# Performance work log

Measured on AMD Instinct MI355X. Metric: run time of the kernel, lower is better.

Reference implementation:

```python
"""One inference step of a conditioned hybrid decoder trunk (DEPTH layers, shared weights for two request groups).

Per layer (pre-RMSNorm, adaLN shift/scale/gate from a per-sequence conditioning vector c):
  x += 0.5 * gate1 * SwiGLU_1(mod(rms(x)))                     (macaron half-step FFN)
  x += gate2 * W_o( sum_b sigmoid(g_b) * Y_b )                  (parallel gated mixers)
      with ONE combined input projection feeding
      A: short gated conv  Y_A = W_A( B * conv3( C * xa ) )
      B: chunked gMLP      Y_B = W_B( u * (tril(W_s) v + b_s) ), chunks of 128, 8 head groups
      C: multi-scale pool  Y_C = scale * GroupLinear( trailing_mean_w(p) - p ), w in (2,4,8,16)
  x += 0.5 * gate3 * SwiGLU_2(mod(rms(x)))
final RMSNorm.

Inputs: x_prompt (BATCH, SEQ, D_MODEL), x_sample (DEC_BATCH, DEC_SEQ, D_MODEL),
  state_conv (DEPTH, DEC_BATCH, CONV_W-1, D_CONV), state_pool (DEPTH, DEC_BATCH, MAX_WIN-1, D_POOL),
  c_prompt (BATCH, D_MODEL), c_sample (DEC_BATCH, D_MODEL), then weights stacked over DEPTH.
Outputs (tuple):
  y_prompt            (BATCH, SEQ, D_MODEL)
  y_sample            (DEC_BATCH, DEC_SEQ, D_MODEL)
  new_conv_prompt     (DEPTH, BATCH, CONV_W-1, D_CONV)       last conv-input rows
  new_conv_sample     (DEPTH, DEC_BATCH, CONV_W-1, D_CONV)
  new_pool_prompt     (DEPTH, BATCH, MAX_WIN-1, D_POOL)      last pooling-input rows
  new_pool_sample     (DEPTH, DEC_BATCH, MAX_WIN-1, D_POOL)
  new_gmlp_v_sample   (DEPTH, DEC_BATCH, DEC_SEQ, D_GMLP)    normalised v rows of the open chunk
"""
import jax, jax.numpy as jnp
from jax import lax
import numpy as np

D_MODEL = 1024
BATCH = 8
SEQ = 2048
DEPTH = 4
DEC_BATCH = 128
DEC_SEQ = 8
PAST_LEN = 16384

D_CONV = D_MODEL // 2
CONV_W = 3
D_GMLP = D_MODEL // 2
G_HEADS = 8
G_HEAD_DIM = D_GMLP // G_HEADS
CHUNK = 128
D_POOL = D_MODEL // 2
POOL_WINDOWS = (2, 4, 8, 16)
POOL_GROUPS = len(POOL_WINDOWS)
POOL_GDIM = D_POOL // POOL_GROUPS
POOL_OUT_GDIM = D_MODEL // POOL_GROUPS
MAX_WIN = max(POOL_WINDOWS)
D_FF = 2816
N_SUB = 3
EPS = 1e-6
IN_SIZES = (D_CONV, D_CONV, D_CONV, D_GMLP, D_GMLP, D_POOL, D_MODEL, D_MODEL, D_MODEL)
IN_COLS = sum(IN_SIZES)
IN_SPLITS = tuple(int(s) for s in np.cumsum(IN_SIZES)[:-1])


def _rmsnorm(x, g):
    xf = x.astype(jnp.float32)
    y = xf * lax.rsqrt(jnp.mean(xf * xf, axis=-1, keepdims=True) + EPS)
    return (y * g.astype(jnp.float32)).astype(x.dtype)


def _layernorm(x, g):
    xf = x.astype(jnp.float32)
    mu = jnp.mean(xf, axis=-1, keepdims=True)
    var = jnp.mean(jnp.square(xf - mu), axis=-1, keepdims=True)
    return ((xf - mu) * lax.rsqrt(var + EPS) * g.astype(jnp.float32)).astype(x.dtype)


def _modulate(h, shift, scale):
    return h * (1 + scale[:, None, :]) + shift[:, None, :]


def _swiglu(h, w_gu, w_dn):
    a, b = jnp.split(h @ w_gu, 2, axis=-1)
    return (jax.nn.silu(a) * b) @ w_dn


def _short_conv(ext, conv_w, L):
    return sum(ext[:, k:k + L] * conv_w[k] for k in range(CONV_W))


def _spatial_gate(v, w_s, b_s):
    bsz, L, _ = v.shape
    w = w_s * jnp.tril(jnp.ones((CHUNK, CHUNK), w_s.dtype))
    bias = b_s.T
    if L < CHUNK:
        vh = v.reshape(bsz, L, G_HEADS, G_HEAD_DIM)
        out = jnp.einsum('hts,bshd->bthd', w[:, :L, :L], vh) + bias[None, :L, :, None]
        return out.reshape(bsz, L, D_GMLP)
    n = -(-L // CHUNK)
    vp = jnp.pad(v, ((0, 0), (0, n * CHUNK - L), (0, 0))).reshape(bsz, n, CHUNK, G_HEADS, G_HEAD_DIM)
    out = jnp.einsum('hts,bnshd->bnthd', w, vp) + bias[None, None, :, :, None]
    return out.reshape(bsz, n * CHUNK, D_GMLP)[:, :L]


def _multi_pool(ext, L, pos0):
    hist = ext.shape[1] - L
    ef = ext.astype(jnp.float32)
    cs = jnp.concatenate([jnp.zeros_like(ef[:, :1]), jnp.cumsum(ef, axis=1)], axis=1)
    pos = pos0 + jnp.arange(L, dtype=jnp.int32)
    outs = []
    for gi, w in enumerate(POOL_WINDOWS):
        cg = cs[:, :, gi * POOL_GDIM:(gi + 1) * POOL_GDIM]
        s = cg[:, hist + 1:hist + 1 + L] - cg[:, hist + 1 - w:hist + 1 - w + L]
        cnt = jnp.minimum(pos + 1, w).astype(jnp.float32)
        outs.append(s / cnt[None, :, None])
    return jnp.concatenate(outs, axis=-1).astype(ext.dtype)


def _mixer(h, hist_conv, hist_pool, pos0, w_in, conv_w, w_out_a, ln_g, w_s, b_s, w_out_b,
           pool_w, pool_scale, w_o):
    bsz, L, _ = h.shape
    xa, bg, cg, u, v, p, ga, gb, gc = jnp.split(h @ w_in, IN_SPLITS, axis=-1)
    ext_c = jnp.concatenate([hist_conv, cg * xa], axis=1)
    y_a = (bg * _short_conv(ext_c, conv_w, L)) @ w_out_a
    new_conv = ext_c[:, -(CONV_W - 1):]
    u = jax.nn.gelu(u, approximate=False)
    v = _layernorm(jax.nn.gelu(v, approximate=False), ln_g)
    y_b = (u * _spatial_gate(v, w_s, b_s)) @ w_out_b
    v_open = v[:, (L // CHUNK) * CHUNK:]
    ext_p = jnp.concatenate([hist_pool, p], axis=1)
    pooled = (_multi_pool(ext_p, L, pos0) - p).reshape(bsz, L, POOL_GROUPS, POOL_GDIM)
    y_c = jnp.einsum('blgc,gcd->blgd', pooled, pool_w).reshape(bsz, L, D_MODEL) * pool_scale
    new_pool = ext_p[:, -(MAX_WIN - 1):]
    merged = jax.nn.sigmoid(ga) * y_a + jax.nn.sigmoid(gb) * y_b + jax.nn.sigmoid(gc) * y_c
    return merged @ w_o, new_conv, new_pool, v_open


def _layer(x, c, hist_conv, hist_pool, pos0, norm_g, w_ada, b_ada, w1_gu, w1_dn, w2_gu, w2_dn,
           w_in, conv_w, w_out_a, ln_g, w_s, b_s, w_out_b, pool_w, pool_scale, w_o):
    bsz = x.shape[0]
    mod = (jax.nn.silu(c) @ w_ada + b_ada).reshape(bsz, N_SUB, 3, D_MODEL)
    h = _modulate(_rmsnorm(x, norm_g[0]), mod[:, 0, 0], mod[:, 0, 1])
    x = x + 0.5 * mod[:, 0, 2][:, None, :] * _swiglu(h, w1_gu, w1_dn)
    h = _modulate(_rmsnorm(x, norm_g[1]), mod[:, 1, 0], mod[:, 1, 1])
    m, new_conv, new_pool, v_open = _mixer(h, hist_conv, hist_pool, pos0, w_in, conv_w, w_out_a,
                                           ln_g, w_s, b_s, w_out_b, pool_w, pool_scale, w_o)
    x = x + mod[:, 1, 2][:, None, :] * m
    h = _modulate(_rmsnorm(x, norm_g[2]), mod[:, 2, 0], mod[:, 2, 1])
    x = x + 0.5 * mod[:, 2, 2][:, None, :] * _swiglu(h, w2_gu, w2_dn)
    return x, new_conv, new_pool, v_open


def setup_inputs(seed: int = 0) -> dict:
    key = jax.random.key(seed)
    ks = jax.random.split(key, 32)
    f32 = jnp.float32

    def nrm(k, shape, scale):
        return jax.random.normal(k, shape, f32) * scale

    return {
        'x_prompt': nrm(ks[0], (BATCH, SEQ, D_MODEL), 1.0),
        'x_sample': nrm(ks[1], (DEC_BATCH, DEC_SEQ, D_MODEL), 1.0),
        'state_conv': nrm(ks[2], (DEPTH, DEC_BATCH, CONV_W - 1, D_CONV), 1.0),
        'state_pool': nrm(ks[3], (DEPTH, DEC_BATCH, MAX_WIN - 1, D_POOL), 1.0),
        'c_prompt': nrm(ks[4], (BATCH, D_MODEL), 1.0),
        'c_sample': nrm(ks[5], (DEC_BATCH, D_MODEL), 1.0),
        'norm_g': 1.0 + nrm(ks[6], (DEPTH, N_SUB, D_MODEL), 0.05),
        'w_ada': nrm(ks[7], (DEPTH, D_MODEL, N_SUB * 3 * D_MODEL), 0.5 * D_MODEL ** -0.5),
        'b_ada': nrm(ks[8], (DEPTH, N_SUB * 3 * D_MODEL), 0.02),
        'w1_gu': nrm(ks[9], (DEPTH, D_MODEL, 2 * D_FF), D_MODEL ** -0.5),
        'w1_dn': nrm(ks[10], (DEPTH, D_FF, D_MODEL), D_FF ** -0.5),
        'w2_gu': nrm(ks[11], (DEPTH, D_MODEL, 2 * D_FF), D_MODEL ** -0.5),
        'w2_dn': nrm(ks[12], (DEPTH, D_FF, D_MODEL), D_FF ** -0.5),
        'w_in': nrm(ks[13], (DEPTH, D_MODEL, IN_COLS), D_MODEL ** -0.5),
        'conv_w': nrm(ks[14], (DEPTH, CONV_W, D_CONV), CONV_W ** -0.5),
        'w_out_a': nrm(ks[15], (DEPTH, D_CONV, D_MODEL), D_CONV ** -0.5),
        'ln_g': 1.0 + nrm(ks[16], (DEPTH, D_GMLP), 0.05),
        'w_s': nrm(ks[17], (DEPTH, G_HEADS, CHUNK, CHUNK), CHUNK ** -0.5),
        'b_s': 1.0 + nrm(ks[18], (DEPTH, G_HEADS, CHUNK), 0.1),
        'w_out_b': nrm(ks[19], (DEPTH, D_GMLP, D_MODEL), D_GMLP ** -0.5),
        'pool_w': nrm(ks[20], (DEPTH, POOL_GROUPS, POOL_GDIM, POOL_OUT_GDIM), POOL_GDIM ** -0.5),
        'pool_scale': 1.0 + nrm(ks[21], (DEPTH, D_MODEL), 0.1),
        'w_o': nrm(ks[22], (DEPTH, D_MODEL, D_MODEL), D_MODEL ** -0.5),
        'final_norm_g': 1.0 + nrm(ks[23], (D_MODEL,), 0.05),
    }


def reference(x_prompt, x_sample, state_conv, state_pool, c_prompt, c_sample, norm_g, w_ada, b_ada,
              w1_gu, w1_dn, w2_gu, w2_dn, w_in, conv_w, w_out_a, ln_g, w_s, b_s, w_out_b,
              pool_w, pool_scale, w_o, final_norm_g):
    xp, xs = x_prompt, x_sample
    bp = xp.shape[0]
    zero_conv = jnp.zeros((bp, CONV_W - 1, D_CONV), xp.dtype)
    zero_pool = jnp.zeros((bp, MAX_WIN - 1, D_POOL), xp.dtype)
    conv_p, conv_s, pool_p, pool_s, v_s = [], [], [], [], []
    for l in range(DEPTH):
        prm = (norm_g[l], w_ada[l], b_ada[l], w1_gu[l], w1_dn[l], w2_gu[l], w2_dn[l], w_in[l],
               conv_w[l], w_out_a[l], ln_g[l], w_s[l], b_s[l], w_out_b[l], pool_w[l],
               pool_scale[l], w_o[l])
        xp, ncp, npp, _ = _layer(xp, c_prompt, zero_conv, zero_pool, 0, *prm)
        xs, ncs, nps, vs = _layer(xs, c_sample, state_conv[l], state_pool[l], PAST_LEN, *prm)
        conv_p.append(ncp)
        pool_p.append(npp)
        conv_s.append(ncs)
        pool_s.append(nps)
        v_s.append(vs)
    y_prompt = _rmsnorm(xp, final_norm_g)
    y_sample = _rmsnorm(xs, final_norm_g)
    new_conv_prompt = jnp.stack(conv_p)
    new_conv_sample = jnp.stack(conv_s)
    new_pool_prompt = jnp.stack(pool_p)
    new_pool_sample = jnp.stack(pool_s)
    new_gmlp_v_sample = jnp.stack(v_s)
    return (y_prompt, y_sample, new_conv_prompt, new_conv_sample, new_pool_prompt, new_pool_sample, new_gmlp_v_sample)
```

## Files before the change

### kernel.hip

```cpp
#include <hip/hip_runtime.h>
#include <hip/hip_cooperative_groups.h>
#include <cstdio>
#include <cstdint>
namespace cg = cooperative_groups;

#define PROBE_PRE 0x0
#define PROBE_MASK 0x00
#ifndef ONE_LAUNCH
#define ONE_LAUNCH 1
#endif

#define GAS __attribute__((address_space(1)))
#define LAS __attribute__((address_space(3)))
typedef unsigned short bf16_t;
typedef short bf16x8 __attribute__((ext_vector_type(8)));
typedef float f32x4 __attribute__((ext_vector_type(4)));
typedef float f32x2 __attribute__((ext_vector_type(2)));
typedef unsigned u32x4 __attribute__((ext_vector_type(4)));
typedef unsigned u32x2 __attribute__((ext_vector_type(2)));

constexpr int D = 1024, TP = 16384, TS = 1024, T = TP + TS, NBATCH = 136, DEPTH = 4, DFF = 2816, NIN = 6144, NADA = 9216;
constexpr int NM = T / 256;
constexpr float EPS = 1e-6f;
constexpr size_t O_YP = 0, O_YS = 16777216, O_CP = 17825792, O_CS = 17858560, O_PP = 18382848, O_PS = 18628608, O_V = 22560768, O_END = 24657920;
// ... 36 lines not shown
__device__ __forceinline__ float bf_lo(unsigned u) { return __uint_as_float(u << 16); }
__device__ __forceinline__ float bf_hi(unsigned u) { return __uint_as_float(u & 0xffff0000u); }
__device__ __forceinline__ void unpack8(const u32x4 r, float (&v)[8]) { v[0] = bf_lo(r.x); v[1] = bf_hi(r.x); v[2] = bf_lo(r.y); v[3] = bf_hi(r.y); v[4] = bf_lo(r.z); v[5] = bf_hi(r.z); v[6] = bf_lo(r.w); v[7] = bf_hi(r.w); }
__device__ __forceinline__ u32x4 pack8(const float (&v)[8]) { u32x4 r; r.x = cvt_pk_bf16(v[0], v[1]); r.y = cvt_pk_bf16(v[2], v[3]); r.z = cvt_pk_bf16(v[4], v[5]); r.w = cvt_pk_bf16(v[6], v[7]); return r; }
__device__ __forceinline__ float fast_sigmoid(float x) { return __builtin_amdgcn_rcpf(1.0f + __builtin_amdgcn_exp2f(-1.44269504089f * x)); }
__device__ __forceinline__ float fast_silu(float x) { return x * fast_sigmoid(x); }
template <class Tp> __device__ __forceinline__ Tp* sel_ptr(bool c, Tp* a, Tp* b) { const unsigned long long ua = (unsigned long long)a, ub = (unsigned long long)b; return (Tp*)(ub ^ ((ua ^ ub) & (0ull - (unsigned long long)c))); }
__device__ __forceinline__ int row_batch(int r) { return r < TP ? (r >> 11) : 8 + ((r - TP) >> 3); }
__device__ __forceinline__ float wave_sum(float v, int lane) {
#pragma unroll
    for (int o = 1; o < 64; o <<= 1) v += __int_as_float(__builtin_amdgcn_ds_bpermute((lane ^ o) << 2, __float_as_int(v)));
    return v;
}
__device__ __forceinline__ f32x2 gelu_pk(f32x2 v) {
    const f32x2 av = __builtin_elementwise_abs(v), d = av * 0.2316418882f + 1.0f;
    f32x2 t; t.x = __builtin_amdgcn_rcpf(d.x); t.y = __builtin_amdgcn_rcpf(d.y);
    f32x2 q = t * 0.5307027145f + (-0.7265760135f); q = q * t + 0.7107068705f; q = q * t + (-0.142248368f); q = q * t + 0.127414796f; q = q * t;
    const f32x2 s = (v * v) * (-0.72134752044f);
    f32x2 e; e.x = __builtin_amdgcn_exp2f(s.x); e.y = __builtin_amdgcn_exp2f(s.y);
    const f32x2 m = v * (q * e), r = v - m;
    f32x2 o; o.x = v.x < 0.f ? m.x : r.x; o.y = v.y < 0.f ? m.y : r.y; return o;
}

namespace pg8 {
constexpr int BM = 256, BK = 64, HALF = 128, HTB = HALF * BK * 2, STAGE_BYTES = 8 * HTB, NXCD = 8, WGM = 8;
__host__ __device__ __forceinline__ int lds_byte(int r, int c) { const int st = (r >> 4) * 2 + (c >> 5), rr = r & 15, cc = c & 31, ob = rr * 64 + cc * 2; return st * 1024 + (ob ^ (((ob >> 9) & 1) << 5)); }
__host__ __device__ __forceinline__ void stage_rc(int b, int& R, int& C) { const int st = b / 1024, sb = b % 1024, swz = sb ^ (((sb >> 9) & 1) << 5); R = (st >> 1) * 16 + swz / 64; C = (st & 1) * 32 + (swz % 64) / 2; }
__host__ __device__ __forceinline__ int perm32(int rho) { const int n = rho >> 4, i = rho & 15; return 8 * (i >> 2) + 4 * n + (i & 3); }

struct Unit { int pm, pn, job; };
struct Gemm { const bf16_t* A; const bf16_t* Bt; int lda, ldb, K, a_pn_off; size_t a_pm_stride, b_pm_stride; };

struct StaticOrder {
    int pm0, nM, nN, nwg, Gp, v, skc, skr, i0, rend;
    __device__ void init(int pm0_, int nM_, int nN_, int G, int c, int cu_off, int cu_cnt, int skc_, int skr_, int i0_ = 0, int rend_ = 1 << 20) { pm0 = pm0_; nM = nM_; nN = nN_; nwg = nM * nN; Gp = cu_cnt; skc = skc_; skr = skr_; i0 = i0_; rend = rend_;
        int vv = c - cu_off; if (vv < 0) vv += G; v = vv < cu_cnt ? vv : -1; }
    __device__ void init(int nM_, int nN_, int G, int c) { init(0, nM_, nN_, G, c, 0, G, 0, 0); }
    __device__ bool next(int i, Unit& u) const {
        if (v < 0) return false;
        const int r0 = v < skc ? skr : 0, r = (r0 > i0 ? r0 : i0) + i;
        if (r >= rend) return false;
        const long L = r < skr ? (long)r * (Gp - skc) + (v - skc) : (long)skr * (Gp - skc) + (long)(r - skr) * Gp + v;
        if (L >= nwg) return false;
        int wgid = (int)L; { const int q = nwg / NXCD, r = nwg % NXCD, xcd = wgid % NXCD, off = wgid / NXCD; wgid = (xcd < r ? xcd * (q + 1) : r * (q + 1) + (xcd - r) * q) + off; }
        const int nig = WGM * nN, gid = wgid / nig, fm = gid * WGM, gsz = (nM - fm) < WGM ? (nM - fm) : WGM;
        u.pm = pm0 + fm + ((wgid % nig) % gsz); u.pn = (wgid % nig) / gsz; return true;
    }
    __device__ __forceinline__ void a_ready(const Unit&) const {}
    __device__ __forceinline__ void done(const Unit&) const {}
};

template <class Epi, class Sched>
__device__ __forceinline__ void gemm_phase(LAS unsigned char* lds, const Gemm g, const Sched& S, const Epi& E, const int tid) {
    const int wid = __builtin_amdgcn_readfirstlane(tid >> 6), lane = tid & 63, wr = wid >> 2, wc = wid & 3, fr = lane & 15, fq = lane >> 4;
    const int nt = g.K / BK;
    unsigned voffA[2], voffB[2];
#pragma unroll
    for (int i = 0; i < 2; ++i) { int R, C; stage_rc(tid * 16 + i * 8192, R, C); const int Rb = Epi::PERM ? ((R & ~31) + perm32(R & 31)) : R;
        voffA[i] = (unsigned)(R * g.lda + C) * 2u; voffB[i] = (unsigned)(Rb * g.ldb + C) * 2u; }
    const size_t kstep = (size_t)(BK * 2);
    const size_t hstepA = (size_t)HALF * g.lda * 2, hstepB = (size_t)HALF * g.ldb * 2;
    const size_t tstepB = 2 * hstepB;
    const size_t pnoffA = (size_t)g.a_pn_off * 2;
    const unsigned ldsw = (unsigned)wid * 1024u;
    const int aoff = lds_byte(wr * 64 + fr, fq * 8), boff = lds_byte(wc * 32 + fr, fq * 8);
#define PG8_SA(b, h) (((b) * 2 + (h)) * HTB)
#define PG8_SB(b, h) ((4 + (b) * 2 + (h)) * HTB)
#define PG8_STAGE(bufoff, gbase, voff) do { _Pragma("unroll") for (int _i = 0; _i < 2; ++_i) \
        __builtin_amdgcn_global_load_lds((const GAS unsigned*)((const char*)(gbase) + (voff)[_i]), (LAS unsigned*)(lds + (bufoff) + ldsw + _i * 8192), 16, 0, 0); } while (0)
#define PG8_LDA(dst, b, h) do { _Pragma("unroll") for (int m = 0; m < 4; ++m) _Pragma("unroll") for (int k = 0; k < 2; ++k) dst[m][k] = *(const LAS bf16x8*)(lds + PG8_SA(b, h) + aoff + m * 2048 + k * 1024); } while (0)
#define PG8_LDB(dst, b, h) do { _Pragma("unroll") for (int n = 0; n < 2; ++n) _Pragma("unroll") for (int k = 0; k < 2; ++k) dst[n][k] = *(const LAS bf16x8*)(lds + PG8_SB(b, h) + boff + n * 2048 + k * 1024); } while (0)
#define PG8_MMA(ai, bj, At, Bt) do { __builtin_amdgcn_s_setprio(1); _Pragma("unroll") for (int m = 0; m < 4; ++m) _Pragma("unroll") for (int n = 0; n < 2; ++n) _Pragma("unroll") for (int k = 0; k < 2; ++k) \
        acc[ai][bj][m][n] = __builtin_amdgcn_mfma_f32_16x16x32_bf16(Bt[n][k], At[m][k], acc[ai][bj][m][n], 0, 0, 0); __builtin_amdgcn_s_setprio(0); } while (0)
#define PG8_WAIT_V(n) asm volatile("s_waitcnt vmcnt(" #n ")" ::: "memory")
#define PG8_WAIT_L(n) asm volatile("s_waitcnt lgkmcnt(" #n ")" ::: "memory")
// ... 278 lines not shown
#pragma unroll
            for (int m = m0; m < m0 + 2; ++m) { const int r = row0 + ai * 128 + m * 16; float q = 0.f;
                if (!uni) ER_LOAD((size_t)row_batch(r) * 36864 + col0);
#pragma unroll
                for (int bj = 0; bj < 2; ++bj) { float x[8]; unpack8(xr[m][bj], x);
#pragma unroll
                    for (int n = 0; n < 2; ++n)
#pragma unroll
                        for (int j = 0; j < 4; ++j) { const float v = x[n * 4 + j] * rc[bj][n][j] + g[bj][n][j] * acc[ai][bj][m][n][j]; q += v * v; x[n * 4 + j] = v * hs[bj][n][j]; }
                    *(GAS u32x4*)(H + (size_t)r * D + col0 + bj * 128) = pack8(x); }
                q += __int_as_float(__builtin_amdgcn_ds_bpermute((ln ^ 16) << 2, __float_as_int(q))); q += __int_as_float(__builtin_amdgcn_ds_bpermute((ln ^ 32) << 2, __float_as_int(q)));
                if (fq == 0) (void)__hip_atomic_fetch_add(ssq + r, (ssq_t)(q * SSQ_SCALE + 0.5f), __ATOMIC_RELAXED, __HIP_MEMORY_SCOPE_AGENT); } }
#undef ER_LOAD
    }
};
struct EpiProj {
    static constexpr bool PERM = true;
    bf16_t* PA; bf16_t* PG; const ssq_t* ssq; const float* sb;
    struct Pre { ssq_t rs[8]; f32x4 sv[2][2]; };
    __device__ __forceinline__ Pre pre(const pg8::Unit& u, int wr, int wc, int fr, int fq) const {
        Pre p; const int row0 = u.pm * 256 + wr * 64 + fr, scol = u.pn * 256 + wc * 32 + 8 * fq;
#pragma unroll
        for (int i = 0; i < 8; ++i) p.rs[i] = *(const GAS ssq_t*)(ssq + row0 + (i >> 2) * 128 + (i & 3) * 16);
        const float* sp = sb + (size_t)(u.pm < 64 ? (u.pm >> 3) : 0) * SB_LD + scol;
#pragma unroll
        for (int bj = 0; bj < 2; ++bj)
#pragma unroll
            for (int n = 0; n < 2; ++n) p.sv[bj][n] = *(const GAS f32x4*)(sp + bj * 128 + 4 * n);
        return p;
    }
    __device__ __forceinline__ void operator()(const f32x4 (&acc)[2][2][4][2], const pg8::Unit& u, int wr, int wc, int fr, int fq, const Pre& p) const {
        const int row0 = u.pm * 256 + wr * 64 + fr, scol = u.pn * 256 + wc * 32 + 8 * fq;
        const int act = (u.pn >= 12) ? 2 : ((u.pn >= 6 && u.pn < 10) ? 1 : 0);
        const bool prod = u.pn < 4;
        bf16_t* P = u.pn >= 12 ? PG + (u.pn - 12) * 256 + wc * 32 + 8 * fq : (prod ? PA + u.pn * 128 + wc * 32 + 8 * fq : (u.pn < 6 ? PA + scol - 512 : PA + scol));
        const bool uni = u.pm < 64;
        float rs[8];
#pragma unroll
        for (int i = 0; i < 8; ++i) rs[i] = (float)p.rs[i] * SSQ_INV;
        f32x4 sv[2][2];
#pragma unroll
        for (int bj = 0; bj < 2; ++bj)
#pragma unroll
            for (int n = 0; n < 2; ++n) sv[bj][n] = p.sv[bj][n];
#pragma unroll
        for (int i = 0; i < 8; ++i) { const int ai = i >> 2, m = i & 3, r = row0 + ai * 128 + m * 16; const float rr = __builtin_amdgcn_rsqf(rs[i] * (1.f / D) + EPS); bf16_t* rowp = P + (size_t)r * 3072;
            if (!uni) { const float* sp = sb + (size_t)row_batch(r) * SB_LD + scol;
#pragma unroll
                for (int bj = 0; bj < 2; ++bj)
#pragma unroll
                    for (int n = 0; n < 2; ++n) sv[bj][n] = *(const GAS f32x4*)(sp + bj * 128 + 4 * n); }
            if (prod) { float v[8];
#pragma unroll
                for (int n = 0; n < 2; ++n)
#pragma unroll
                    for (int j = 0; j < 4; ++j) v[n * 4 + j] = (acc[ai][0][m][n][j] * rr + sv[0][n][j]) * (acc[ai][1][m][n][j] * rr + sv[1][n][j]);
                *(GAS u32x4*)rowp = pack8(v); }
            else
#pragma unroll
            for (int bj = 0; bj < 2; ++bj) { float v[8];
#pragma unroll
                for (int n = 0; n < 2; ++n)
#pragma unroll
                    for (int j = 0; j < 4; ++j) v[n * 4 + j] = acc[ai][bj][m][n][j] * rr + sv[bj][n][j];
                if (act == 1) {
#pragma unroll
                    for (int q = 0; q < 4; ++q) { const f32x2 o = gelu_pk((f32x2){v[2 * q], v[2 * q + 1]}); v[2 * q] = o.x; v[2 * q + 1] = o.y; } }
                else if (act == 2) {
#pragma unroll
                    for (int q = 0; q < 8; ++q) v[q] = fast_sigmoid(v[q]); }
                *(GAS u32x4*)(rowp + bj * 128) = pack8(v); } }
    }
};
struct EpiMix {
    static constexpr bool PERM = true;
    bf16_t* MgP; bf16_t* MgSv; const bf16_t* sg0; const float* ps0;
    struct Pre {}; __device__ __forceinline__ Pre pre(const pg8::Unit&, int, int, int, int) const { return Pre{}; }
    __device__ __forceinline__ void operator()(f32x4 (&acc)[2][2][4][2], const pg8::Unit& u, int wr, int wc, int fr, int fq, const Pre&) const {
        const int row0 = u.pm * 256 + wr * 64 + fr, col0 = u.pn * 256 + wc * 32 + 8 * fq, job = u.job;
        bf16_t* Mg = sel_ptr(u.pm < 64, MgP, MgSv);
        const bf16_t* gN = sg0 + (job == 0 ? 0 : (job == 1 ? 1024 : 2048));
        const bf16_t* gD = sg0 + (job == 0 ? 1024 : 2048);
        float sc[2][8];
#pragma unroll
        for (int bj = 0; bj < 2; ++bj) { const int c = col0 + bj * 128; const f32x4 p0 = *(const GAS f32x4*)(ps0 + c), p1 = *(const GAS f32x4*)(ps0 + c + 4);
            sc[bj][0] = p0[0]; sc[bj][1] = p0[1]; sc[bj][2] = p0[2]; sc[bj][3] = p0[3]; sc[bj][4] = p1[0]; sc[bj][5] = p1[1]; sc[bj][6] = p1[2]; sc[bj][7] = p1[3]; }
#pragma unroll
        for (int am = 0; am < 4; ++am) { const int ai = am >> 1, m0 = (am & 1) * 2;
            u32x4 nr[4][2], dr[4][2];
#pragma unroll
            for (int m = m0; m < m0 + 2; ++m)
// ... 80 lines not shown
    __syncthreads();
}

__device__ __forceinline__ int opaque_lane() { int l; asm volatile("v_mbcnt_lo_u32_b32 %0, -1, 0\n\tv_mbcnt_hi_u32_b32 %0, -1, %0" : "=v"(l)); return l; }
__device__ __forceinline__ void dep_signal(unsigned* cnt, bool leader) {
    if (leader) { __builtin_amdgcn_fence(__ATOMIC_RELEASE, "agent"); asm volatile("s_waitcnt vmcnt(0)" ::: "memory"); (void)xb_add(cnt, 1u); }
}
__device__ __forceinline__ void dep_wait(unsigned* cnt, unsigned need, bool leader) {
    if (leader) { unsigned sp = 0; while (xb_ld(cnt) < need) { __builtin_amdgcn_s_sleep(2); if (++sp > (1u << 22)) break; }
        __builtin_amdgcn_fence(__ATOMIC_ACQUIRE, "agent"); asm volatile("s_waitcnt vmcnt(0)" ::: "memory"); }
    __syncthreads();
}
struct Args { const float* in[24]; float* out; unsigned char* ws; int ph_lo, ph_hi; };
typedef const __attribute__((address_space(4))) Args* ArgsP;
enum { I_XP = 0, I_XS, I_SCONV, I_SPOOL, I_CP, I_CS, I_NORMG, I_WADA, I_BADA, I_W1GU, I_W1DN, I_W2GU, I_W2DN, I_WIN, I_CONVW, I_WOA, I_LNG, I_WS, I_BS, I_WOB, I_POOLW, I_POOLS, I_WO, I_FNG };
constexpr int NPH = 3 + 8 * DEPTH + 1;

__device__ __forceinline__ void conv_item(const float* W, int K, int N, bf16_t* WT, int ldk, int mode, int rowoff, LAS float* scr, int item, int lane) {
    const int nblk = N / 32, kb = item / nblk, nb = item % nblk, k0 = 64 * kb, n0 = 32 * nb;
    const GAS float* rowp = (const GAS float*)W + (size_t)k0 * N + n0;
    const unsigned loff = (unsigned)((lane >> 5) * N + (lane & 31));
    float tv[32];
#pragma unroll
    for (int i = 0; i < 32; ++i) tv[i] = (rowp + (size_t)(2 * i) * N)[loff];
#pragma unroll
    for (int i = 0; i < 32; ++i) scr[(2 * i + (lane >> 5)) * 33 + (lane & 31)] = tv[i];
    LDS_WAIT();
    const int c = lane & 7;
#pragma unroll
    for (int j = 0; j < 4; ++j) { const int n = (lane >> 3) + 8 * j; const LAS float* s = scr + (8 * c) * 33 + n;
        u32x4 o; o.x = cvt_pk_bf16(s[0 * 33], s[1 * 33]); o.y = cvt_pk_bf16(s[2 * 33], s[3 * 33]); o.z = cvt_pk_bf16(s[4 * 33], s[5 * 33]); o.w = cvt_pk_bf16(s[6 * 33], s[7 * 33]);
        int nn = n0 + n;
        if (mode == 1) { const int half = nn >= DFF ? 1 : 0, jj = nn - half * DFF; nn = (jj >> 7) * 256 + half * 128 + (jj & 127); }
        if (mode == 2) { if (nn < 512) nn = (nn >> 7) * 256 + (nn & 127); else if (nn < 1024) nn = 512 + nn; else if (nn < 1536) { const int jj = nn - 1024; nn = (jj >> 7) * 256 + 128 + (jj & 127); } }
        *(GAS u32x4*)(WT + (size_t)(rowoff + nn) * ldk + k0 + 8 * c) = o; }
    LDS_WAIT();
}
constexpr int IT_GU = 16 * 176, IT_DN = 44 * 32, IT_IN = 16 * 192, IT_OA = 8 * 32, IT_PL = 64, IT_WO = 16 * 32, IT_ADA = 16 * 288;
constexpr int IT_LAYER = 2 * IT_GU + 2 * IT_DN + IT_IN + 2 * IT_OA + IT_PL + IT_WO + IT_ADA;

__device__ __forceinline__ void phase_prologue(ArgsP a, LAS unsigned char* lds, int gw, int NGW, int wave, int lane) {
    unsigned char* ws = a->ws;
    LAS float* scr = (LAS float*)(lds + wave * 16384);
    for (int it = gw; it < DEPTH * IT_LAYER; it += NGW) {
        const int l = it / IT_LAYER; int r = it - l * IT_LAYER;
        bf16_t* LW = (bf16_t*)(ws + WS_W + (size_t)l * LW_SIZE);
        if (r < IT_GU) { conv_item(a->in[I_W1GU] + (size_t)l * 1024 * 5632, 1024, 5632, LW + LW_GU1 / 2, 1024, 1, 0, scr, r, lane); continue; } r -= IT_GU;
        if (r < IT_DN) { conv_item(a->in[I_W1DN] + (size_t)l * 2816 * 1024, 2816, 1024, LW + LW_DN1 / 2, 2816, 0, 0, scr, r, lane); continue; } r -= IT_DN;
        if (r < IT_GU) { conv_item(a->in[I_W2GU] + (size_t)l * 1024 * 5632, 1024, 5632, LW + LW_GU2 / 2, 1024, 1, 0, scr, r, lane); continue; } r -= IT_GU;
        if (r < IT_DN) { conv_item(a->in[I_W2DN] + (size_t)l * 2816 * 1024, 2816, 1024, LW + LW_DN2 / 2, 2816, 0, 0, scr, r, lane); continue; } r -= IT_DN;
        if (r < IT_IN) { conv_item(a->in[I_WIN] + (size_t)l * 1024 * 6144, 1024, 6144, LW + LW_IN / 2, 1024, 2, 0, scr, r, lane); continue; } r -= IT_IN;
        if (r < IT_OA) { conv_item(a->in[I_WOA] + (size_t)l * 512 * 1024, 512, 1024, LW + LW_OA / 2, 512, 0, 0, scr, r, lane); continue; } r -= IT_OA;
        if (r < IT_OA) { conv_item(a->in[I_WOB] + (size_t)l * 512 * 1024, 512, 1024, LW + LW_OB / 2, 512, 0, 0, scr, r, lane); continue; } r -= IT_OA;
        if (r < IT_PL) { const int g = r >> 4; conv_item(a->in[I_POOLW] + (size_t)(l * 4 + g) * 128 * 256, 128, 256, LW + LW_PL / 2, 128, 0, g * 256, scr, r & 15, lane); continue; } r -= IT_PL;
        if (r < IT_WO) { conv_item(a->in[I_WO] + (size_t)l * 1024 * 1024, 1024, 1024, LW + LW_WO / 2, 1024, 0, 0, scr, r, lane); continue; } r -= IT_WO;
        conv_item(a->in[I_WADA] + (size_t)l * 1024 * 9216, 1024, 9216, (bf16_t*)(ws + WS_ADAW), 1024, 0, l * 9216, scr, r, lane);
    }
    const int gt = gw * 64 + lane, NGT = NGW * 64;
    { GAS unsigned* CA = (GAS unsigned*)(ws + WS_CA);
      for (int i = gt; i < 256 * 512; i += NGT) { const int b = i >> 9, k = (i & 511) * 2; float v0 = 0.f, v1 = 0.f;
        if (b < NBATCH) { const float* c = b < 8 ? a->in[I_CP] + (size_t)b * D : a->in[I_CS] + (size_t)(b - 8) * D; v0 = fast_silu(c[k]); v1 = fast_silu(c[k + 1]); }
        CA[i] = cvt_pk_bf16(v0, v1); } }
    { const GAS f32x2* sp = (const GAS f32x2*)a->in[I_SPOOL]; GAS unsigned* hp = (GAS unsigned*)(ws + WS_HISTP);
      for (int i = gt; i < DEPTH * 128 * 15 * 256; i += NGT) { const f32x2 v = sp[i]; hp[i] = cvt_pk_bf16(v.x, v.y); }
      const GAS f32x2* sc = (const GAS f32x2*)a->in[I_SCONV]; GAS unsigned* hc = (GAS unsigned*)(ws + WS_HISTC);
      for (int i = gt; i < DEPTH * 128 * 2 * 256; i += NGT) { const f32x2 v = sc[i]; hc[i] = cvt_pk_bf16(v.x, v.y); } }
    for (int i = gt; i < DEPTH * 8 * 128 * 64; i += NGT) { const int s = (i & 63) * 2, t = (i >> 6) & 127, lh = i >> 13, l = lh >> 3;
        const float* W = a->in[I_WS] + (size_t)lh * 128 * 128; bf16_t* LW = (bf16_t*)(ws + WS_W + (size_t)l * LW_SIZE);
        const float w0 = W[t * 128 + s], w1 = W[t * 128 + s + 1];
        ((GAS unsigned*)(LW + LW_TRIL / 2))[(size_t)(lh & 7) * 8192 + t * 64 + (s >> 1)] = cvt_pk_bf16(s <= t ? w0 : 0.f, s + 1 <= t ? w1 : 0.f);
        const int t8 = t & 7, s8 = s & 7; const bool same = (t >> 3) == (s >> 3);
        const float z0 = (same && s8 <= t8) ? W[t8 * 128 + s8] : 0.f, z1 = (same && s8 + 1 <= t8) ? W[t8 * 128 + s8 + 1] : 0.f;
        ((GAS unsigned*)(LW + LW_SAMP / 2))[(size_t)(lh & 7) * 8192 + t * 64 + (s >> 1)] = cvt_pk_bf16(z0, z1); }
}

__device__ __forceinline__ void phase_prep0(ArgsP a, int gw, int NGW, int lane) {
    const float* MOD = (const float*)(a->ws + WS_MOD); bf16_t* H = (bf16_t*)(a->ws + WS_H); ssq_t* SSQ = (ssq_t*)(a->ws + WS_SSQ);
    for (int row = gw; row < T; row += NGW) {
        const GAS f32x4* xr = (const GAS f32x4*)(row < TP ? a->in[I_XP] + (size_t)row * D : a->in[I_XS] + (size_t)(row - TP) * D) + lane;
        const float* mrow = MOD + (size_t)row_batch(row) * 36864 + D;
        GAS u32x2* o = (GAS u32x2*)(H + (size_t)row * D) + lane;
        float s = 0.f;
#pragma unroll
        for (int j = 0; j < 4; ++j) { const f32x4 v = xr[64 * j]; s += (v.x * v.x + v.y * v.y) + (v.z * v.z + v.w * v.w);
// ... 60 lines not shown
#pragma unroll
      for (int mt = 0; mt < 8; ++mt)
#pragma unroll
          for (int nt = 0; nt < 4; ++nt) acc[mt][nt] = (f32x4){0.f, 0.f, 0.f, 0.f};
      int wi = 0;
#pragma unroll
      for (int ks = 0; ks < 4; ++ks) { bf16x8 vf[4];
#pragma unroll
          for (int nt = 0; nt < 4; ++nt) { const int dd = h * 64 + 16 * nt + fr; vf[nt] = *(const LAS bf16x8*)(vT + dd * VT_PITCH + ((((4 * ks + fq) ^ (dd >> 3)) & 15) << 3)); }
#pragma unroll
          for (int mt = 0; mt < 8; ++mt) if (mt >= 2 * ks) { const bf16x8 wf = wfr[wi]; ++wi;
#pragma unroll
              for (int nt = 0; nt < 4; ++nt) acc[mt][nt] = __builtin_amdgcn_mfma_f32_16x16x32_bf16(vf[nt], wf, acc[mt][nt], 0, 0, 0); } }
      const float* bs = a->in[I_BS] + (size_t)(l * 8 + h) * 128;
#pragma unroll
      for (int mt = 0; mt < 8; ++mt) { const int t = 16 * mt + fr, row = r0 + t; const float bias = bs[samp ? (t & 7) : t];
          u32x2 ur[4];
#pragma unroll
          for (int nt = 0; nt < 4; ++nt) ur[nt] = *(const GAS u32x2*)(P + (size_t)row * 3072 + 1536 + h * 64 + 16 * nt + 4 * fq);
#pragma unroll
          for (int nt = 0; nt < 4; ++nt) { const int d = h * 64 + 16 * nt + 4 * fq;
              u32x2 w; w.x = cvt_pk_bf16((acc[mt][nt][0] + bias) * bf_lo(ur[nt].x), (acc[mt][nt][1] + bias) * bf_hi(ur[nt].x));
              w.y = cvt_pk_bf16((acc[mt][nt][2] + bias) * bf_lo(ur[nt].y), (acc[mt][nt][3] + bias) * bf_hi(ur[nt].y));
              *(GAS u32x2*)(Y + (size_t)row * D + 512 + d) = w; } }
    }
    __syncthreads();
}
__device__ __forceinline__ void convpool_unit(ArgsP a, int l, int cu, int wave, int lane) {
    const bf16_t* P = (const bf16_t*)(a->ws + WS_PA); bf16_t* Y = (bf16_t*)(a->ws + WS_YAB); bf16_t* YC = (bf16_t*)(a->ws + WS_YC); float* out = a->out;
    const int r0 = 32 * cu + 4 * wave; const bool samp = r0 >= TP;
    const int tpos0 = samp ? ((r0 - TP) & 7) : (r0 & 2047), sq = samp ? ((r0 - TP) >> 3) : (r0 >> 11), L = samp ? 8 : 2048; const unsigned d = 8u * (unsigned)lane;
    const bf16_t* Pr = P + (size_t)r0 * 3072;
    bf16_t* Yr = Y + (size_t)r0 * D; bf16_t* YCr = YC + (size_t)r0 * 512;
    { u32x4 xa[6], bg[4];
      const bf16_t* hc = (const bf16_t*)(a->ws + WS_HISTC) + (size_t)(l * 128 + sq) * 2 * 512;
#pragma unroll
      for (int k = 0; k < 6; ++k) { const int tp = tpos0 - 2 + k;
          if (tp >= 0) xa[k] = *(const GAS u32x4*)(Pr + (k - 2) * 3072 + d);
          else if (samp) xa[k] = *(const GAS u32x4*)(hc + (2 + tp) * 512 + d);
          else xa[k] = (u32x4){0u, 0u, 0u, 0u}; }
#pragma unroll
      for (int j = 0; j < 4; ++j) bg[j] = *(const GAS u32x4*)(Pr + j * 3072 + 512 + d);
      float cw[3][8];
#pragma unroll
      for (int k = 0; k < 3; ++k) { const float* cwp = a->in[I_CONVW] + (size_t)(l * 3 + k) * 512; const f32x4 c0 = *(const GAS f32x4*)(cwp + d), c1 = *(const GAS f32x4*)(cwp + 4 + d);
          cw[k][0] = c0[0]; cw[k][1] = c0[1]; cw[k][2] = c0[2]; cw[k][3] = c0[3]; cw[k][4] = c1[0]; cw[k][5] = c1[1]; cw[k][6] = c1[2]; cw[k][7] = c1[3]; }
      float ci[6][8];
#pragma unroll
      for (int k = 0; k < 6; ++k) unpack8(xa[k], ci[k]);
#pragma unroll
      for (int j = 0; j < 4; ++j) { float b8[8], ya[8]; unpack8(bg[j], b8);
#pragma unroll
          for (int q = 0; q < 8; ++q) ya[q] = b8[q] * (cw[0][q] * ci[j][q] + cw[1][q] * ci[j + 1][q] + cw[2][q] * ci[j + 2][q]);
          *(GAS u32x4*)(Yr + j * D + d) = pack8(ya); }
      if (tpos0 == L - 4) {
#pragma unroll
          for (int j = 2; j < 4; ++j) { float* o = out + (samp ? O_CS : O_CP) + ((size_t)(l * (samp ? 128 : 8) + sq) * 2 + (j - 2)) * 512;
              *(GAS f32x4*)(o + d) = (f32x4){ci[j + 2][0], ci[j + 2][1], ci[j + 2][2], ci[j + 2][3]}; *(GAS f32x4*)(o + 4 + d) = (f32x4){ci[j + 2][4], ci[j + 2][5], ci[j + 2][6], ci[j + 2][7]}; } }
    }
    { const int w = 2 << (lane >> 4);
      const bf16_t* hp = (const bf16_t*)(a->ws + WS_HISTP) + (size_t)(l * 128 + sq) * 15 * 512;
      u32x4 raw[19];
#pragma unroll
      for (int i = 0; i < 19; ++i) { const int tp = tpos0 + 3 - i; raw[i] = (u32x4){0u, 0u, 0u, 0u};
          if (i < 5 || i < w + 3) {
              if (tp >= 0) raw[i] = *(const GAS u32x4*)(Pr + (3 - i) * 3072 + 2560 + d);
              else if (samp) raw[i] = *(const GAS u32x4*)(hp + (15 + tp) * 512 + d); } }
      float o[4][8], pc[4][8];
#pragma unroll
      for (int j = 0; j < 4; ++j)
#pragma unroll
          for (int q = 0; q < 8; ++q) { o[j][q] = 0.f; pc[j][q] = 0.f; }
#pragma unroll
      for (int i = 0; i < 19; ++i) { float p8[8]; unpack8(raw[i], p8);
#pragma unroll
          for (int j = 0; j < 4; ++j) { const int ii = i - 3 + j;
              if (ii >= 0 && ii < 16) { const float m = ii < w ? 1.f : 0.f;
#pragma unroll
                  for (int q = 0; q < 8; ++q) o[j][q] += m * p8[q]; }
              if (ii == 0) {
#pragma unroll
                  for (int q = 0; q < 8; ++q) pc[j][q] = p8[q]; } } }
// ... 31 lines not shown
    int redo = 0;
    for (int ph = ph_lo; ph < ph_hi; ++ph) {
        ArgsP a = (ArgsP)__builtin_amdgcn_kernarg_segment_ptr(); asm volatile("" : "+s"(a));
        int wave = wave0; asm volatile("" : "+s"(wave));
#define TID() (wave * 64 + opaque_lane())
        unsigned char* ws = a->ws; asm volatile("" : "+s"(ws));
        const int gw = bx * 8 + wave, NGW = G * 8;
        float* MOD = (float*)(ws + WS_MOD); ssq_t* SSQ = (ssq_t*)(ws + WS_SSQ); float* SB = (float*)(ws + WS_SB);
        constexpr size_t TSTEP1K = (size_t)256 * 1024 * 2;
        if (ph == 0) phase_prologue(a, lds, gw, NGW, wave, opaque_lane());
        else if (ph == 1) {
            pg8::Gemm g{(const bf16_t*)(ws + WS_CA), (const bf16_t*)(ws + WS_ADAW), 1024, 1024, 1024, 0, 0, 0}; pg8::StaticOrder S; S.init(1, 36864 / 256, G, bx);
            EpiAda E{MOD, a->in[I_BADA], a->in[I_NORMG], (bf16_t*)(ws + WS_SH)};
            pg8::gemm_phase<EpiAda, pg8::StaticOrder>(lds, g, S, E, TID());
        } else if (ph == 2) {
            for (int sidx = 0; sidx < 3; ++sidx) { const int tid2 = TID();
                pg8::Gemm g{(const bf16_t*)(ws + WS_SH) + (size_t)sidx * 256 * 1024, (const bf16_t*)(ws + WS_W + (sidx == 0 ? LW_GU1 : (sidx == 1 ? LW_IN : LW_GU2))), 1024, 1024, 1024, 0, 3 * TSTEP1K, LW_SIZE};
                pg8::StaticOrder S; S.init(0, 4, sidx == 1 ? 24 : 22, G, bx, sidx == 0 ? 0 : (sidx == 1 ? 88 : 184), sidx == 0 ? 88 : (sidx == 1 ? 96 : 72), 0, 0);
                EpiSB E{SB, sidx == 0 ? 0 : (sidx == 1 ? 5632 : 11776)};
                pg8::gemm_phase<EpiSB, pg8::StaticOrder>(lds, g, S, E, tid2);
            }
            phase_prep0(a, gw, NGW, opaque_lane());
        } else if (ph == NPH - 1) phase_final(a, gw, NGW, opaque_lane());
        else {
            const int l = (ph - 3) >> 3, k = (ph - 3) & 7;
            const bf16_t* LW = (const bf16_t*)(ws + WS_W + (size_t)l * LW_SIZE);
            unsigned* DEP = (unsigned*)(ws + WS_CTL) + 8192 + 64 * 2 * (l * 8 + k);
            bf16_t* GSv = (bf16_t*)(ws + WS_GS) - (size_t)TP * DFF; bf16_t* MGSv = (bf16_t*)(ws + WS_MGS) - (size_t)TP * D;
            if (k == 3) {
                if (bx < T / 128) gmlp_unit(a, lds, l, bx, wave, opaque_lane());
                else for (int u = bx - T / 128; u < T / 32; u += G - T / 128) convpool_unit(a, l, u, wave, opaque_lane());
            } else {
                const bool lastl = (l == DEPTH - 1);
                const int nsteps = (k == 0) ? 3 : (k == 2) ? 3 : (k == 6) ? (lastl ? 6 : 4) : 1;
                for (int st = 0; st < nsteps; ++st) {
                    int ek = 0, samp = 0, jl = l, jsub = 0, nN = 4, cu_off = 0, cu_cnt = G, skc = 0, skr = 0, sig = -1, wt = -1, gu2 = 0, ri0 = 0, rend = 1 << 20; unsigned wneed = 16u;
                    if (k == 0) { if (st == 0) { if (l > 0) { ek = 2; samp = 1; jl = l - 1; jsub = 2; cu_cnt = 16; sig = 0; } }
                                  else if (st == 1) { ek = 1; nN = 22; if (l > 0) { skc = 16; skr = 3; } }
                                  else { ek = 1; samp = 1; nN = 22; cu_off = 168; cu_cnt = 88; if (l > 0) wt = 0; } }
                    else if (k == 1) { ek = 2; jsub = 0; }
                    else if (k == 2) { if (st == 0) { ek = 2; samp = 1; jsub = 0; cu_cnt = 16; sig = 0; }
                                       else if (st == 1) { ek = 3; nN = 24; skc = 16; skr = 3; }
                                       else { ek = 3; samp = 1; nN = 24; cu_off = 160; cu_cnt = 96; wt = 0; } }
                    else if (k == 4) { ek = 4; }
                    else if (k == 5) { ek = 2; jsub = 1; }
                    else if (k == 6 && !lastl) { if (st == 0) { ek = 4; samp = 1; cu_cnt = 16; sig = 0; }
                                       else if (st == 1) { ek = 2; samp = 1; jsub = 1; cu_cnt = 16; wt = 0; sig = 1; }
                                       else if (st == 2) { ek = 1; gu2 = 1; nN = 22; skc = 16; skr = 4; }
                                       else { ek = 1; gu2 = 1; samp = 1; nN = 22; cu_off = 168; cu_cnt = 88; wt = 1; } }
                    else if (k == 6) {
                                       if (st == 0) { ek = 4; samp = 1; cu_cnt = 16; sig = 0; }
                                       else if (st == 1) { ek = 2; samp = 1; jsub = 1; cu_cnt = 16; wt = 0; sig = 1; }
                                       else if (st == 2) { ek = 1; gu2 = 1; nN = 22; skc = 16; skr = 5; rend = 3; }
                                       else if (st == 3) { ek = 1; gu2 = 1; samp = 1; nN = 22; cu_off = 168; cu_cnt = 88; wt = 1; sig = 2; }
                                       else if (st == 4) { ek = 1; gu2 = 1; nN = 22; skc = 16; skr = 5; ri0 = 3; }
                                       else { ek = 2; samp = 1; jsub = 2; cu_cnt = 16; wt = 2; wneed = 88u; } }
                    else { ek = 2; jsub = 2; }
                    if (ek == 0) continue;
                    pg8::StaticOrder S; S.init(samp ? 64 : 0, samp ? 4 : 64, nN, G, bx, cu_off, cu_cnt, skc, skr, ri0, rend);
                    pg8::Unit u0; const bool mine = S.next(0, u0);
                    const bool leader = (TID() == 0);
                    if (wt >= 0 && mine) dep_wait(DEP + 64 * wt, wneed, leader);
                    const bf16_t* JW = (const bf16_t*)(ws + WS_W + (size_t)jl * LW_SIZE);
                    if (ek == 1) {
                        pg8::Gemm g{(const bf16_t*)(ws + WS_H), LW + (gu2 ? LW_GU2 : LW_GU1) / 2, 1024, 1024, 1024, 0, TSTEP1K, 0};
                        EpiSwiglu E{(bf16_t*)(ws + WS_G), GSv, SSQ + (size_t)(3 * l + (gu2 ? 2 : 0)) * T, SB + l * SB_LAYER + (gu2 ? 11776 : 0)};
                        pg8::gemm_phase<EpiSwiglu, pg8::StaticOrder>(lds, g, S, E, TID());
                    } else if (ek == 2) {
                        pg8::Gemm g; float sc;
                        if (jsub == 1) { g = pg8::Gemm{samp ? (const bf16_t*)MGSv : (const bf16_t*)(ws + WS_MG), JW + LW_WO / 2, 1024, 1024, 1024, 0, TSTEP1K, 0}; sc = 1.0f; }
                        else { g = pg8::Gemm{samp ? (const bf16_t*)GSv : (const bf16_t*)(ws + WS_G), JW + (jsub == 0 ? LW_DN1 : LW_DN2) / 2, DFF, DFF, DFF, 0, (size_t)256 * DFF * 2, 0}; sc = 0.5f; }
                        const int nsub = jsub == 2 ? 0 : jsub + 1, nl = jsub == 2 ? (jl == DEPTH - 1 ? jl : jl + 1) : jl; const int fin = (jsub == 2 && jl == DEPTH - 1) ? 1 : 0;
                        EpiResid E{MOD + jl * NADA + (jsub * 3 + 2) * D, MOD + jl * NADA + (jsub * 3 + 1) * D, MOD + nl * NADA + (nsub * 3 + 1) * D, (bf16_t*)(ws + WS_H), SSQ + (size_t)(3 * jl + jsub + 1) * T, sc, fin};
                        pg8::gemm_phase<EpiResid, pg8::StaticOrder>(lds, g, S, E, TID());
                    } else if (ek == 3) {
                        pg8::Gemm g{(const bf16_t*)(ws + WS_H), LW + LW_IN / 2, 1024, 1024, 1024, 0, TSTEP1K, 0};
                        EpiProj E{(bf16_t*)(ws + WS_PA), (bf16_t*)(ws + WS_PG), SSQ + (size_t)(3 * l + 1) * T, SB + l * SB_LAYER + 5632};
                        pg8::gemm_phase<EpiProj, pg8::StaticOrder>(lds, g, S, E, TID());
                    } else {
                        const pg8::Gemm gj[3] = { pg8::Gemm{(const bf16_t*)(ws + WS_YAB), LW + LW_OA / 2, 1024, 512, 512, 0, TSTEP1K, 0},
                                                  pg8::Gemm{(const bf16_t*)(ws + WS_YAB) + 512, LW + LW_OB / 2, 1024, 512, 512, 0, TSTEP1K, 0},
                                                  pg8::Gemm{(const bf16_t*)(ws + WS_YC), LW + LW_PL / 2, 512, 128, 128, 128, (size_t)256 * 512 * 2, 0} };
                        EpiMix E{(bf16_t*)(ws + WS_MG), MGSv, (const bf16_t*)(ws + WS_PG), a->in[I_POOLS] + (size_t)l * D};
                        pg8::gemm_phase3<EpiMix, pg8::StaticOrder>(lds, gj, S, E, TID());
                    }
                    if (sig >= 0 && mine) dep_signal(DEP + 64 * sig, leader);
                }
            }
        }
#if ONE_LAUNCH
        if (PROBE_PRE && ph < 3 && ((PROBE_PRE >> ph) & 1)) { if (!redo) { redo = 1; --ph; } else redo = 0; }
        if (PROBE_MASK && ph >= 3 && ph < NPH - 1 && ((PROBE_MASK >> ((ph - 3) & 7)) & 1)) { if (!redo) { redo = 1; --ph; } else redo = 0; }
// ... 31 lines not shown
```

Measured before the change: 4.434 ms.

## Reschedule sample-path SwiGLU and projection steps and move C*xa gating into conv unit

The sample-batch SwiGLU_1 gate-up GEMM moves out of phase 0 and into phase 2, where it runs concurrently with the first slice of the prompt input projection. The prompt projection is split into a first row handled on otherwise idle CUs plus an offset remainder, and dependency counters are adjusted to match. The projection epilogue no longer fuses the C*xa product or applies the matching column permutation. The conv unit now loads the C columns separately and multiplies them in, using 1.0 as the gate for history rows. This trades extra global reads in the conv stage for a simpler epilogue and better CU balance across phases.

```diff
diff --git a/kernel.hip b/kernel.hip
--- a/kernel.hip
+++ b/kernel.hip
@@ -92,15 +92,15 @@
 struct Gemm { const bf16_t* A; const bf16_t* Bt; int lda, ldb, K, a_pn_off; size_t a_pm_stride, b_pm_stride; };
 
 struct StaticOrder {
-    int pm0, nM, nN, nwg, Gp, v, skc, skr, i0, rend;
-    __device__ void init(int pm0_, int nM_, int nN_, int G, int c, int cu_off, int cu_cnt, int skc_, int skr_, int i0_ = 0, int rend_ = 1 << 20) { pm0 = pm0_; nM = nM_; nN = nN_; nwg = nM * nN; Gp = cu_cnt; skc = skc_; skr = skr_; i0 = i0_; rend = rend_;
+    int pm0, nM, nN, nwg, Gp, v, skc, skr, i0, rend, lofs;
+    __device__ void init(int pm0_, int nM_, int nN_, int G, int c, int cu_off, int cu_cnt, int skc_, int skr_, int i0_ = 0, int rend_ = 1 << 20, int lofs_ = 0) { pm0 = pm0_; lofs = lofs_; nM = nM_; nN = nN_; nwg = nM * nN; Gp = cu_cnt; skc = skc_; skr = skr_; i0 = i0_; rend = rend_;
         int vv = c - cu_off; if (vv < 0) vv += G; v = vv < cu_cnt ? vv : -1; }
     __device__ void init(int nM_, int nN_, int G, int c) { init(0, nM_, nN_, G, c, 0, G, 0, 0); }
     __device__ bool next(int i, Unit& u) const {
         if (v < 0) return false;
         const int r0 = v < skc ? skr : 0, r = (r0 > i0 ? r0 : i0) + i;
         if (r >= rend) return false;
-        const long L = r < skr ? (long)r * (Gp - skc) + (v - skc) : (long)skr * (Gp - skc) + (long)(r - skr) * Gp + v;
+        const long L = lofs + (r < skr ? (long)r * (Gp - skc) + (v - skc) : (long)skr * (Gp - skc) + (long)(r - skr) * Gp + v);
         if (L >= nwg) return false;
         int wgid = (int)L; { const int q = nwg / NXCD, r = nwg % NXCD, xcd = wgid % NXCD, off = wgid / NXCD; wgid = (xcd < r ? xcd * (q + 1) : r * (q + 1) + (xcd - r) * q) + off; }
         const int nig = WGM * nN, gid = wgid / nig, fm = gid * WGM, gsz = (nM - fm) < WGM ? (nM - fm) : WGM;
@@ -445,8 +445,7 @@
     __device__ __forceinline__ void operator()(const f32x4 (&acc)[2][2][4][2], const pg8::Unit& u, int wr, int wc, int fr, int fq, const Pre& p) const {
         const int row0 = u.pm * 256 + wr * 64 + fr, scol = u.pn * 256 + wc * 32 + 8 * fq;
         const int act = (u.pn >= 12) ? 2 : ((u.pn >= 6 && u.pn < 10) ? 1 : 0);
-        const bool prod = u.pn < 4;
-        bf16_t* P = u.pn >= 12 ? PG + (u.pn - 12) * 256 + wc * 32 + 8 * fq : (prod ? PA + u.pn * 128 + wc * 32 + 8 * fq : (u.pn < 6 ? PA + scol - 512 : PA + scol));
+        bf16_t* P = u.pn >= 12 ? PG + (u.pn - 12) * 256 + wc * 32 + 8 * fq : PA + scol;
         const bool uni = u.pm < 64;
         float rs[8];
 #pragma unroll
@@ -463,13 +462,6 @@
                 for (int bj = 0; bj < 2; ++bj)
 #pragma unroll
                     for (int n = 0; n < 2; ++n) sv[bj][n] = *(const GAS f32x4*)(sp + bj * 128 + 4 * n); }
-            if (prod) { float v[8];
-#pragma unroll
-                for (int n = 0; n < 2; ++n)
-#pragma unroll
-                    for (int j = 0; j < 4; ++j) v[n * 4 + j] = (acc[ai][0][m][n][j] * rr + sv[0][n][j]) * (acc[ai][1][m][n][j] * rr + sv[1][n][j]);
-                *(GAS u32x4*)rowp = pack8(v); }
-            else
 #pragma unroll
             for (int bj = 0; bj < 2; ++bj) { float v[8];
 #pragma unroll
@@ -616,7 +608,6 @@
         u32x4 o; o.x = cvt_pk_bf16(s[0 * 33], s[1 * 33]); o.y = cvt_pk_bf16(s[2 * 33], s[3 * 33]); o.z = cvt_pk_bf16(s[4 * 33], s[5 * 33]); o.w = cvt_pk_bf16(s[6 * 33], s[7 * 33]);
         int nn = n0 + n;
         if (mode == 1) { const int half = nn >= DFF ? 1 : 0, jj = nn - half * DFF; nn = (jj >> 7) * 256 + half * 128 + (jj & 127); }
-        if (mode == 2) { if (nn < 512) nn = (nn >> 7) * 256 + (nn & 127); else if (nn < 1024) nn = 512 + nn; else if (nn < 1536) { const int jj = nn - 1024; nn = (jj >> 7) * 256 + 128 + (jj & 127); } }
         *(GAS u32x4*)(WT + (size_t)(rowoff + nn) * ldk + k0 + 8 * c) = o; }
     LDS_WAIT();
 }
@@ -633,7 +624,7 @@
         if (r < IT_DN) { conv_item(a->in[I_W1DN] + (size_t)l * 2816 * 1024, 2816, 1024, LW + LW_DN1 / 2, 2816, 0, 0, scr, r, lane); continue; } r -= IT_DN;
         if (r < IT_GU) { conv_item(a->in[I_W2GU] + (size_t)l * 1024 * 5632, 1024, 5632, LW + LW_GU2 / 2, 1024, 1, 0, scr, r, lane); continue; } r -= IT_GU;
         if (r < IT_DN) { conv_item(a->in[I_W2DN] + (size_t)l * 2816 * 1024, 2816, 1024, LW + LW_DN2 / 2, 2816, 0, 0, scr, r, lane); continue; } r -= IT_DN;
-        if (r < IT_IN) { conv_item(a->in[I_WIN] + (size_t)l * 1024 * 6144, 1024, 6144, LW + LW_IN / 2, 1024, 2, 0, scr, r, lane); continue; } r -= IT_IN;
+        if (r < IT_IN) { conv_item(a->in[I_WIN] + (size_t)l * 1024 * 6144, 1024, 6144, LW + LW_IN / 2, 1024, 0, 0, scr, r, lane); continue; } r -= IT_IN;
         if (r < IT_OA) { conv_item(a->in[I_WOA] + (size_t)l * 512 * 1024, 512, 1024, LW + LW_OA / 2, 512, 0, 0, scr, r, lane); continue; } r -= IT_OA;
         if (r < IT_OA) { conv_item(a->in[I_WOB] + (size_t)l * 512 * 1024, 512, 1024, LW + LW_OB / 2, 512, 0, 0, scr, r, lane); continue; } r -= IT_OA;
         if (r < IT_PL) { const int g = r >> 4; conv_item(a->in[I_POOLW] + (size_t)(l * 4 + g) * 128 * 256, 128, 256, LW + LW_PL / 2, 128, 0, g * 256, scr, r & 15, lane); continue; } r -= IT_PL;
@@ -760,13 +751,13 @@
     const int tpos0 = samp ? ((r0 - TP) & 7) : (r0 & 2047), sq = samp ? ((r0 - TP) >> 3) : (r0 >> 11), L = samp ? 8 : 2048; const unsigned d = 8u * (unsigned)lane;
     const bf16_t* Pr = P + (size_t)r0 * 3072;
     bf16_t* Yr = Y + (size_t)r0 * D; bf16_t* YCr = YC + (size_t)r0 * 512;
-    { u32x4 xa[6], bg[4];
+    { u32x4 xa[6], cg[6], bg[4];
       const bf16_t* hc = (const bf16_t*)(a->ws + WS_HISTC) + (size_t)(l * 128 + sq) * 2 * 512;
 #pragma unroll
       for (int k = 0; k < 6; ++k) { const int tp = tpos0 - 2 + k;
-          if (tp >= 0) xa[k] = *(const GAS u32x4*)(Pr + (k - 2) * 3072 + d);
-          else if (samp) xa[k] = *(const GAS u32x4*)(hc + (2 + tp) * 512 + d);
-          else xa[k] = (u32x4){0u, 0u, 0u, 0u}; }
+          if (tp >= 0) { xa[k] = *(const GAS u32x4*)(Pr + (k - 2) * 3072 + d); cg[k] = *(const GAS u32x4*)(Pr + (k - 2) * 3072 + 1024 + d); }
+          else if (samp) { xa[k] = *(const GAS u32x4*)(hc + (2 + tp) * 512 + d); cg[k] = (u32x4){0x3f803f80u, 0x3f803f80u, 0x3f803f80u, 0x3f803f80u}; }
+          else { xa[k] = (u32x4){0u, 0u, 0u, 0u}; cg[k] = xa[k]; } }
 #pragma unroll
       for (int j = 0; j < 4; ++j) bg[j] = *(const GAS u32x4*)(Pr + j * 3072 + 512 + d);
       float cw[3][8];
@@ -775,7 +766,9 @@
           cw[k][0] = c0[0]; cw[k][1] = c0[1]; cw[k][2] = c0[2]; cw[k][3] = c0[3]; cw[k][4] = c1[0]; cw[k][5] = c1[1]; cw[k][6] = c1[2]; cw[k][7] = c1[3]; }
       float ci[6][8];
 #pragma unroll
-      for (int k = 0; k < 6; ++k) unpack8(xa[k], ci[k]);
+      for (int k = 0; k < 6; ++k) { float x8[8], c8[8]; unpack8(xa[k], x8); unpack8(cg[k], c8);
+#pragma unroll
+          for (int q = 0; q < 8; ++q) ci[k][q] = c8[q] * x8[q]; }
 #pragma unroll
       for (int j = 0; j < 4; ++j) { float b8[8], ya[8]; unpack8(bg[j], b8);
 #pragma unroll
@@ -873,16 +866,17 @@
                 else for (int u = bx - T / 128; u < T / 32; u += G - T / 128) convpool_unit(a, l, u, wave, opaque_lane());
             } else {
                 const bool lastl = (l == DEPTH - 1);
-                const int nsteps = (k == 0) ? 3 : (k == 2) ? 3 : (k == 6) ? (lastl ? 6 : 4) : 1;
+                const int nsteps = (k == 0) ? 2 : (k == 2) ? 5 : (k == 6) ? (lastl ? 6 : 4) : 1;
                 for (int st = 0; st < nsteps; ++st) {
-                    int ek = 0, samp = 0, jl = l, jsub = 0, nN = 4, cu_off = 0, cu_cnt = G, skc = 0, skr = 0, sig = -1, wt = -1, gu2 = 0, ri0 = 0, rend = 1 << 20; unsigned wneed = 16u;
+                    int ek = 0, samp = 0, jl = l, jsub = 0, nN = 4, cu_off = 0, cu_cnt = G, skc = 0, skr = 0, sig = -1, wt = -1, gu2 = 0, ri0 = 0, rend = 1 << 20, lofs = 0; unsigned wneed = 16u;
                     if (k == 0) { if (st == 0) { if (l > 0) { ek = 2; samp = 1; jl = l - 1; jsub = 2; cu_cnt = 16; sig = 0; } }
-                                  else if (st == 1) { ek = 1; nN = 22; if (l > 0) { skc = 16; skr = 3; } }
-                                  else { ek = 1; samp = 1; nN = 22; cu_off = 168; cu_cnt = 88; if (l > 0) wt = 0; } }
+                                  else { ek = 1; nN = 22; if (l > 0) { skc = 16; skr = 3; } } }
                     else if (k == 1) { ek = 2; jsub = 0; }
-                    else if (k == 2) { if (st == 0) { ek = 2; samp = 1; jsub = 0; cu_cnt = 16; sig = 0; }
-                                       else if (st == 1) { ek = 3; nN = 24; skc = 16; skr = 3; }
-                                       else { ek = 3; samp = 1; nN = 24; cu_off = 160; cu_cnt = 96; wt = 0; } }
+                    else if (k == 2) { if (st == 0) { ek = 1; samp = 1; nN = 22; cu_off = 16; cu_cnt = 88; sig = 0; }
+                                       else if (st == 1) { ek = 2; samp = 1; jsub = 0; cu_cnt = 16; wt = 0; wneed = 88u; sig = 1; }
+                                       else if (st == 2) { ek = 3; nN = 24; cu_off = 104; cu_cnt = 152; rend = 1; }
+                                       else if (st == 3) { ek = 3; nN = 24; skc = 16; skr = 3; lofs = 152; }
+                                       else { ek = 3; samp = 1; nN = 24; cu_off = 160; cu_cnt = 96; wt = 1; } }
                     else if (k == 4) { ek = 4; }
                     else if (k == 5) { ek = 2; jsub = 1; }
                     else if (k == 6 && !lastl) { if (st == 0) { ek = 4; samp = 1; cu_cnt = 16; sig = 0; }
@@ -898,7 +892,7 @@
                                        else { ek = 2; samp = 1; jsub = 2; cu_cnt = 16; wt = 2; wneed = 88u; } }
                     else { ek = 2; jsub = 2; }
                     if (ek == 0) continue;
-                    pg8::StaticOrder S; S.init(samp ? 64 : 0, samp ? 4 : 64, nN, G, bx, cu_off, cu_cnt, skc, skr, ri0, rend);
+                    pg8::StaticOrder S; S.init(samp ? 64 : 0, samp ? 4 : 64, nN, G, bx, cu_off, cu_cnt, skc, skr, ri0, rend, lofs);
                     pg8::Unit u0; const bool mine = S.next(0, u0);
                     const bool leader = (TID() == 0);
                     if (wt >= 0 && mine) dep_wait(DEP + 64 * wt, wneed, leader);
```

Measured after the change: 4.359 ms. About the same (-1.7%).
